# Optimization experiments

Measured on AMD Instinct MI355X. Metric: run time of the kernel, lower is better.

The kernel has to match this reference:

```python
"""Hybrid decoder trunk layer: macaron SwiGLU FFN pair around a parallel-branch token mixer.

The two mixers are a causal multi-scale pooling mixer and sliding-window GQA with
attention sinks, QK-norm and a T5 relative-position bias. Their outputs are merged by
Griffin-style per-channel sigmoid gates and passed through one output projection. Every
sub-layer is adaLN-modulated by a per-sequence conditioning vector c.

Inputs:  x (BATCH, SEQ, D_MODEL) float32, c (BATCH, D_MODEL) float32, per-layer weights
         with a leading DEPTH axis, and one relative-bias table (32, N_HEADS) shared by all layers.
Output:  (BATCH, SEQ, D_MODEL)
"""
import jax, jax.numpy as jnp
from jax import lax
import numpy as np

D_MODEL = 2048
BATCH = 1
SEQ = 8192
DEPTH = 1

N_SUB = 3
D_FF = 5632
POOL_WINDOWS = (2, 4, 8, 16)
POOL_GROUPS = len(POOL_WINDOWS)
POOL_GROUP_W = D_MODEL // 8
POOL_W = POOL_GROUPS * POOL_GROUP_W
HEAD_DIM = 64
N_HEADS = 16
N_KV_HEADS = 2
GQA_GROUP = N_HEADS // N_KV_HEADS
WINDOW = 128
BLK = 128
NUM_BUCKETS = 32
MAX_EXACT = NUM_BUCKETS // 2
REL_MAX_DIST = 128
EPS = 1e-6
NEG_INF = -1e30
IN_SPLITS = (POOL_W, N_HEADS * HEAD_DIM, N_KV_HEADS * HEAD_DIM, N_KV_HEADS * HEAD_DIM, D_MODEL, D_MODEL)
IN_W = sum(IN_SPLITS)


def rms_norm(x, g):
    xf = x.astype(jnp.float32)
    y = xf * lax.rsqrt(jnp.mean(xf * xf, axis=-1, keepdims=True) + EPS)
    return (y * g.astype(jnp.float32)).astype(x.dtype)


def modulate(h, shift, scale):
    return h * (1 + scale) + shift


def swiglu(h, w_gu, w_down):
    g, u = jnp.split(h @ w_gu, 2, axis=-1)
    return (jax.nn.silu(g) * u) @ w_down


def multiscale_pool(u, pool_mix, pool_scale):
    """u: (B, S, POOL_W). Each group: causal trailing mean over w positions (cumsum form),
    minus the token, then per-group linear map and per-channel scale."""
    B, S, _ = u.shape
    uf = u.astype(jnp.float32).reshape(B, S, POOL_GROUPS, POOL_GROUP_W)
    cs = jnp.pad(jnp.cumsum(uf, axis=1), ((0, 0), (1, 0), (0, 0), (0, 0)))
    t1 = np.arange(1, S + 1)
    outs = []
    for gi, w in enumerate(POOL_WINDOWS):
        lo = np.maximum(t1 - w, 0)
        cnt = np.minimum(t1, w).astype(np.float32)[None, :, None]
        win_sum = cs[:, 1:, gi] - cs[:, lo, gi]
        outs.append(win_sum / cnt - uf[:, :, gi])
    pooled = jnp.stack(outs, axis=2).astype(u.dtype)
    mixed = jnp.einsum('bsgc,gcd->bsgd', pooled, pool_mix)
    return mixed.reshape(B, S, POOL_W) * pool_scale


def rel_bucket_band():
    """T5 causal bucket index for query-local ql (BLK) vs band key j (2*BLK)."""
    ql = np.arange(BLK)[:, None]
    j = np.arange(2 * BLK)[None, :]
    n = np.clip(BLK + ql - j, 0, None)
    nf = np.maximum(n, 1).astype(np.float32)
    large = MAX_EXACT + (np.log(nf / MAX_EXACT) / np.log(REL_MAX_DIST / MAX_EXACT)
                         * (NUM_BUCKETS - MAX_EXACT)).astype(np.int32)
    large = np.minimum(large, NUM_BUCKETS - 1)
    return np.where(n < MAX_EXACT, n, large).astype(np.int32)


def band_mask(nb):
    qpos = (np.arange(nb)[:, None, None] * BLK + np.arange(BLK)[None, :, None])
    kpos = ((np.arange(nb)[:, None, None] - 1) * BLK + np.arange(2 * BLK)[None, None, :])
    dist = qpos - kpos
    return (dist >= 0) & (dist < WINDOW) & (kpos >= 0)


def swa_sink_attention(q, k, v, q_gain, k_gain, sinks, rel_bias):
    """q: (B,S,H,hd); k,v: (B,S,KV,hd). Causal sliding-window GQA in banded 128-blocks with
    per-head sink logits, QK-RMSNorm and T5 bias. Returns (B, S, H*hd)."""
    B, S = q.shape[:2]
    nb = S // BLK
    q = rms_norm(q, q_gain)
    k = rms_norm(k, k_gain)
    qb = q.reshape(B, nb, BLK, N_KV_HEADS, GQA_GROUP, HEAD_DIM)

    def band(t):
        tb = t.reshape(B, nb, BLK, N_KV_HEADS, HEAD_DIM)
        prev = jnp.pad(tb, ((0, 0), (1, 0), (0, 0), (0, 0), (0, 0)))[:, :nb]
        return jnp.concatenate([prev, tb], axis=2)

    kband, vband = band(k), band(v)
    logits = jnp.einsum('bnqkgd,bnjkd->bnkgqj', qb, kband).astype(jnp.float32) * (HEAD_DIM ** -0.5)
    bias = rel_bias.astype(jnp.float32)[rel_bucket_band()]
    bias = jnp.transpose(bias, (2, 0, 1)).reshape(N_KV_HEADS, GQA_GROUP, BLK, 2 * BLK)
    logits = logits + bias
    mask = band_mask(nb)[None, :, None, None]
    logits = jnp.where(mask, logits, NEG_INF)
    sink = jnp.broadcast_to(sinks.astype(jnp.float32).reshape(1, 1, N_KV_HEADS, GQA_GROUP, 1, 1),
                            logits.shape[:-1] + (1,))
    p = jax.nn.softmax(jnp.concatenate([logits, sink], axis=-1), axis=-1)[..., :-1]
    out = jnp.einsum('bnkgqj,bnjkd->bnqkgd', p.astype(v.dtype), vband)
    return out.reshape(B, S, N_HEADS * HEAD_DIM)


def setup_inputs(seed: int = 0) -> dict:
    key = jax.random.key(seed)
    ks = jax.random.split(key, 24)
    L = DEPTH

    def dense(k, shape, fan_in):
        return jax.random.normal(k, shape, jnp.float32) * (fan_in ** -0.5)

    def gain(k, shape, s=0.05):
        return 1.0 + s * jax.random.normal(k, shape, jnp.float32)

    return {
        "x": jax.random.normal(ks[0], (BATCH, SEQ, D_MODEL), jnp.float32),
        "c": jax.random.normal(ks[1], (BATCH, D_MODEL), jnp.float32),
        "w_ada": dense(ks[2], (L, D_MODEL, 3 * N_SUB * D_MODEL), D_MODEL),
        "b_ada": 0.02 * jax.random.normal(ks[3], (L, 3 * N_SUB * D_MODEL), jnp.float32),
        "g_ffn1": gain(ks[4], (L, D_MODEL)),
        "w_ffn1_gu": dense(ks[5], (L, D_MODEL, 2 * D_FF), D_MODEL),
        "w_ffn1_down": dense(ks[6], (L, D_FF, D_MODEL), D_FF),
        "g_mix": gain(ks[7], (L, D_MODEL)),
        "w_in": dense(ks[8], (L, D_MODEL, IN_W), D_MODEL),
        "pool_mix": dense(ks[9], (L, POOL_GROUPS, POOL_GROUP_W, POOL_GROUP_W), POOL_GROUP_W),
        "pool_scale": gain(ks[10], (L, POOL_W), 0.1),
        "w_pool_up": dense(ks[11], (L, POOL_W, D_MODEL), POOL_W),
        "q_gain": gain(ks[12], (L, HEAD_DIM)),
        "k_gain": gain(ks[13], (L, HEAD_DIM)),
        "sinks": jax.random.normal(ks[14], (L, N_HEADS), jnp.float32),
        "rel_bias": 0.5 * jax.random.normal(ks[15], (NUM_BUCKETS, N_HEADS), jnp.float32),
        "w_attn_up": dense(ks[16], (L, N_HEADS * HEAD_DIM, D_MODEL), N_HEADS * HEAD_DIM),
        "w_o": dense(ks[17], (L, D_MODEL, D_MODEL), D_MODEL),
        "g_ffn2": gain(ks[18], (L, D_MODEL)),
        "w_ffn2_gu": dense(ks[19], (L, D_MODEL, 2 * D_FF), D_MODEL),
        "w_ffn2_down": dense(ks[20], (L, D_FF, D_MODEL), D_FF),
    }


def reference(x, c, w_ada, b_ada, g_ffn1, w_ffn1_gu, w_ffn1_down, g_mix, w_in, pool_mix,
              pool_scale, w_pool_up, q_gain, k_gain, sinks, rel_bias, w_attn_up, w_o,
              g_ffn2, w_ffn2_gu, w_ffn2_down):
    B, S, D = x.shape
    split_idx = [int(s) for s in np.cumsum(IN_SPLITS)[:-1]]
    for l in range(DEPTH):
        mod = (jax.nn.silu(c) @ w_ada[l] + b_ada[l]).reshape(B, 3 * N_SUB, 1, D)

        h = modulate(rms_norm(x, g_ffn1[l]), mod[:, 0], mod[:, 1])
        x = x + 0.5 * mod[:, 2] * swiglu(h, w_ffn1_gu[l], w_ffn1_down[l])

        h = modulate(rms_norm(x, g_mix[l]), mod[:, 3], mod[:, 4])
        z = h @ w_in[l]
        u_pool, q, k, v, ga, gb = jnp.split(z, split_idx, axis=-1)
        y_pool = multiscale_pool(u_pool, pool_mix[l], pool_scale[l]) @ w_pool_up[l]
        y_attn = swa_sink_attention(
            q.reshape(B, S, N_HEADS, HEAD_DIM),
            k.reshape(B, S, N_KV_HEADS, HEAD_DIM),
            v.reshape(B, S, N_KV_HEADS, HEAD_DIM),
            q_gain[l], k_gain[l], sinks[l], rel_bias) @ w_attn_up[l]
        merged = jax.nn.sigmoid(ga) * y_pool + jax.nn.sigmoid(gb) * y_attn
        x = x + mod[:, 5] * (merged @ w_o[l])

        h = modulate(rms_norm(x, g_ffn2[l]), mod[:, 6], mod[:, 7])
        x = x + 0.5 * mod[:, 8] * swiglu(h, w_ffn2_gu[l], w_ffn2_down[l])
    return x
```

## Files before the change

kernel.hip:

```cpp
#include <hip/hip_runtime.h>
#include <cstdio>
#include <cstdint>


#ifndef PHASE_MASK
#define PHASE_MASK 0xFFFF
#endif
#define LAS __attribute__((address_space(3)))
typedef unsigned short bf16;
typedef short bf16x8 __attribute__((ext_vector_type(8)));
typedef short s16x4 __attribute__((ext_vector_type(4)));
typedef float f32x4 __attribute__((ext_vector_type(4)));
typedef float f32x2 __attribute__((ext_vector_type(2)));
typedef unsigned u32x4 __attribute__((ext_vector_type(4)));
typedef unsigned u32x2 __attribute__((ext_vector_type(2)));
typedef __bf16 bf16x2_t __attribute__((ext_vector_type(2)));

__device__ __forceinline__ unsigned pk2(float lo, float hi) { f32x2 v = {lo, hi}; bf16x2_t b = __builtin_convertvector(v, bf16x2_t); return __builtin_bit_cast(unsigned, b); }
__device__ __forceinline__ float bflo(unsigned w) { return __uint_as_float(w << 16); }
__device__ __forceinline__ float bfhi(unsigned w) { return __uint_as_float(w & 0xffff0000u); }
__device__ __forceinline__ float sigmoid_f(float x) { return __builtin_amdgcn_rcpf(1.f + __builtin_amdgcn_exp2f(-1.4426950408889634f * x)); }

constexpr int S = 8192, D = 2048, FF = 5632, INW = 6400, PW = 1024, AW = 1024, KVW = 128, NH = 16, HD = 64;
constexpr int LDP = D + 64;
constexpr int NMOD = 9 * D;
constexpr float EPS = 1e-6f;
constexpr float LOG2E = 1.4426950408889634f;

constexpr size_t MiB = 1u << 20;
constexpr size_t WS_CTL = 0, CTL_ZERO_BYTES = 64 * 1024;
constexpr size_t WS_MODP = 1 * MiB;
constexpr size_t WS_MOD = 2 * MiB + 512 * 1024;
constexpr size_t WS_BWIN = WS_MOD + 128 * 1024, WS_BWGU = WS_MOD + 192 * 1024;
constexpr size_t WS_ROWP = 3 * MiB;
constexpr size_t WS_BPIN = 4 * MiB;
constexpr size_t WS_BPGU = 5 * MiB;
constexpr size_t WS_WGU1 = 8 * MiB;
constexpr size_t WS_WD1 = WS_WGU1 + 46 * MiB;
constexpr size_t WS_WIN = WS_WD1 + 22 * MiB;
constexpr size_t WS_WPM = WS_WIN + 26 * MiB;
constexpr size_t WS_WPU = WS_WPM + 1 * MiB;
constexpr size_t WS_WAU = WS_WPU + 4 * MiB;
constexpr size_t WS_WO = WS_WAU + 4 * MiB;
constexpr size_t WS_WGU2 = WS_WO + 9 * MiB;
constexpr size_t WS_WD2 = WS_WGU2 + 46 * MiB;
constexpr size_t WS_H = WS_WD2 + 22 * MiB;
constexpr size_t WS_BIG = WS_H + 34 * MiB;
constexpr size_t WS_ACT = WS_BIG;
constexpr size_t WS_U = WS_BIG;
constexpr size_t WS_Q = WS_U + 32 * MiB;
constexpr size_t WS_K = WS_Q + 16 * MiB;
constexpr size_t WS_V = WS_K + 2 * MiB;
constexpr size_t WS_GA = WS_V + 2 * MiB;
constexpr size_t WS_GB = WS_GA + 32 * MiB;
constexpr size_t WS_POOLED = WS_GB + 32 * MiB;
constexpr size_t WS_MIXED = WS_POOLED + 16 * MiB;
constexpr size_t WS_ATT = WS_MIXED + 16 * MiB;
constexpr size_t WS_MERGED = WS_ATT + 16 * MiB;
constexpr size_t WS_HX = WS_MERGED + 34 * MiB;
constexpr size_t WS_END = WS_HX + 34 * MiB;
static_assert(WS_ACT + (size_t)S * FF * 2 <= WS_END, "act fits in the big region");
constexpr int CW_BAR = 1024, CW_QHEAD = 8192, CW_CVDONE = 8256, CW_PANEL = 12288;

namespace pg8 {
constexpr int BM = 256, BK = 64, HALF = 128, HTB = HALF * BK * 2, STAGE_BYTES = 8 * HTB, NXCD = 8, WGM = 8;
__device__ __forceinline__ int lds_byte(int r, int c) { const int st = (r >> 4) * 2 + (c >> 5), rr = r & 15, cc = c & 31, ob = rr * 64 + cc * 2; return st * 1024 + (ob ^ (((ob >> 9) & 1) << 5)); }
__device__ __forceinline__ void stage_rc(int b, int& R, int& C) { const int st = b / 1024, sb = b % 1024, swz = sb ^ (((sb >> 9) & 1) << 5); R = (st >> 1) * 16 + swz / 64; C = (st & 1) * 32 + (swz % 64) / 2; }
__device__ __forceinline__ int perm32(int rho) { const int n = rho >> 4, i = rho & 15; return 8 * (i >> 2) + 4 * n + (i & 3); }

struct Unit { int pm, pn, kind, rowbase, halfm; const char* A; const char* B; };

struct Sched {
    int split_round, split_mod;
    int nM, nN, nwg, G, c, dual, r_lo, r_hi, mode;
    const char *A0, *B0, *A1, *B1; size_t a_tile, b_tile, a_pn;
// ... 183 lines not shown
        for (int bj = 0; bj < 2; ++bj)
#pragma unroll
            for (int n = 0; n < 2; ++n) { gv[bj][n] = *(const f32x4*)(gate + col0 + bj * HALF + 4 * n) * gsc;
                if constexpr (NEXT) an[bj][n] = *(const f32x4*)(gn + col0 + bj * HALF + 4 * n) * (*(const f32x4*)(scn + col0 + bj * HALF + 4 * n) + 1.0f); }
#pragma unroll
        for (int ai = 0; ai < 2; ++ai)
#pragma unroll
            for (int m = 0; m < 4; ++m) { const int row = row0 + ai * HALF + m * 16; const size_t off = (size_t)row * D + col0; float ss = 0.f;
#pragma unroll
                for (int bj = 0; bj < 2; ++bj) {
                    const f32x4 b0 = *(const f32x4*)(base + off + bj * HALF), b1 = *(const f32x4*)(base + off + bj * HALF + 4);
                    const f32x4 x0 = b0 + gv[bj][0] * acc[ai][bj][m][0], x1 = b1 + gv[bj][1] * acc[ai][bj][m][1];
                    *(f32x4*)(out + off + bj * HALF) = x0; *(f32x4*)(out + off + bj * HALF + 4) = x1;
                    if constexpr (NEXT) {
                        ss += ((x0[0] * x0[0] + x0[1] * x0[1]) + (x0[2] * x0[2] + x0[3] * x0[3])) + ((x1[0] * x1[0] + x1[1] * x1[1]) + (x1[2] * x1[2] + x1[3] * x1[3]));
                        *(u32x4*)(XA + (size_t)row * LDP + col0 + bj * HALF) = pack8(x0 * an[bj][0], x1 * an[bj][1]); } }
                if constexpr (NEXT) { ss += __shfl_xor(ss, 16); ss += __shfl_xor(ss, 32); if (fq == 0) rowpart[(size_t)row * 32 + u.pn * 4 + wc] = ss; }
                if (m & 1) asm volatile("" ::: "memory"); }
        return false;
    }
};
struct EpiIn {
    float* U; bf16* Q; bf16* Kb; bf16* Vb; bf16* GA; bf16* GB; const float* rowpart; const float* bias;
    __device__ __forceinline__ bool operator()(AccRef acc, const Unit& u, int wr, int wc, int fr, int fq) const {
        const int row0 = u.rowbase + wr * 64 + fr, cw = wc * 32 + 8 * fq; const int pn = u.pn;
        apply_rs_bias(acc, rowpart, u.rowbase + wr * 64, fr, bias, pn * BM + cw, u.halfm);
        if (pn < 4) {
#pragma unroll
            for (int ai = 0; ai < 2; ++ai) if (!(ai == 1 && u.halfm))
#pragma unroll
                for (int m = 0; m < 4; ++m) { float* rp = U + (size_t)(row0 + ai * HALF + m * 16) * PW + pn * BM + cw;
// ... 59 lines not shown
#pragma unroll
            for (int m = 0; m < 4; ++m)
#pragma unroll
                for (int bj = 0; bj < 2; ++bj) w[m][bj] = *(const u32x4*)(G + (size_t)(row0 + ai * HALF + m * 16) * D + col0 + bj * HALF);
#pragma unroll
            for (int m = 0; m < 4; ++m)
#pragma unroll
                for (int bj = 0; bj < 2; ++bj) { const u32x4 wv = w[m][bj];
                    const f32x4 g0 = {bflo(wv.x), bfhi(wv.x), bflo(wv.y), bfhi(wv.y)}, g1 = {bflo(wv.z), bfhi(wv.z), bflo(wv.w), bfhi(wv.w)};
                    if (first) {
#pragma unroll
                        for (int j = 0; j < 4; ++j) { acc[ai][bj][m][0][j] *= g0[j]; acc[ai][bj][m][1][j] *= g1[j]; } }
                    else { f32x4 o0, o1;
#pragma unroll
                        for (int j = 0; j < 4; ++j) { o0[j] = acc[ai][bj][m][0][j] * g0[j]; o1[j] = acc[ai][bj][m][1][j] * g1[j]; }
                        *(u32x4*)(O + (size_t)(row0 + ai * HALF + m * 16) * LDP + col0 + bj * HALF) = pack8(o0, o1); } }
            asm volatile("" ::: "memory"); }
        return first;
    }
};
}

constexpr int RING_BYTES = 131072;
constexpr int MISC_OFF = RING_BYTES + 320;
constexpr int TAB_OFF = RING_BYTES + 1024;
constexpr int LDS_BYTES = 163840;

#define XB_TMO      128
#define XB_XCNT(j)  (256  + 64 * (j))
#define XB_XSUB(j)  (1280 + 64 * (j))
#define XB_XGEN(j)  (2304 + 64 * (j))
// ... 127 lines not shown
        *(u32x4*)(c.WT + (size_t)(c.dst_row0 + n) * c.ldt + c.k0 + 8 * cc) = o; }
    LDS_WAIT(); asm volatile("" ::: "memory");
}
__device__ __forceinline__ int in_row(int n0) { if (n0 < 2304) return n0; const int o = n0 - 2304, g = o >= D ? 1 : 0, jj = o - g * D; return 2304 + (jj >> 7) * 256 + g * 128 + (jj & 127); }
__device__ __forceinline__ int gu_row(int n0) { const int half = n0 >= FF ? 1 : 0, jj = n0 - half * FF; return (jj >> 7) * 256 + half * 128 + (jj & 127); }

struct Ptrs {
    const float *x, *c, *w_ada, *b_ada, *g_ffn1, *w_gu1, *w_d1, *g_mix, *w_in, *pool_mix, *pool_scale, *w_pu, *q_gain, *k_gain, *sinks, *rel_bias, *w_au, *w_o, *g_ffn2, *w_gu2, *w_d2;
    float* out; unsigned char* ws;
};

__device__ __forceinline__ CvItem cv_desc(const Ptrs& P, int r, const LAS float* sh3, const LAS float* sh6) {
    unsigned char* ws = P.ws; CvItem c; c.bpart = nullptr; c.sh = sh3;
    constexpr int I_GU = (D / 64) * (2 * FF / 32), I_DN = (FF / 64) * (D / 32), I_IN = (D / 64) * (INW / 32), I_PM = 4 * (256 / 64) * (256 / 32), I_UP = (1024 / 64) * (D / 32);
    if (r < I_GU) { const int nblk = 2 * FF / 32, kb = r / nblk, nb = r % nblk;
        c.W = P.w_gu1; c.N = 2 * FF; c.WT = (bf16*)(ws + WS_WGU1); c.ldt = LDP; c.dst_row0 = gu_row(nb * 32); c.k0 = kb * 64; c.n0 = nb * 32; return c; }
    r -= I_GU;
    if (r < I_GU) { const int nblk = 2 * FF / 32, kb = r / nblk, nb = r % nblk;
        c.W = P.w_gu2; c.N = 2 * FF; c.WT = (bf16*)(ws + WS_WGU2); c.ldt = LDP; c.dst_row0 = gu_row(nb * 32); c.k0 = kb * 64; c.n0 = nb * 32; c.sh = sh6; c.bpart = (float*)(ws + WS_BPGU) + (size_t)kb * (2 * FF); return c; }
    r -= I_GU;
    if (r < 2 * I_DN) { const bool second = r >= I_DN; if (second) r -= I_DN; const int nblk = D / 32, kb = r / nblk, nb = r % nblk;
        c.W = second ? P.w_d2 : P.w_d1; c.N = D; c.WT = (bf16*)(ws + (second ? WS_WD2 : WS_WD1)); c.ldt = FF; c.dst_row0 = nb * 32; c.k0 = kb * 64; c.n0 = nb * 32; return c; }
    r -= 2 * I_DN;
    if (r < I_IN) { const int nblk = INW / 32, kb = r / nblk, nb = r % nblk;
        c.W = P.w_in; c.N = INW; c.WT = (bf16*)(ws + WS_WIN); c.ldt = LDP; c.dst_row0 = in_row(nb * 32); c.k0 = kb * 64; c.n0 = nb * 32; c.bpart = (float*)(ws + WS_BPIN) + (size_t)kb * INW; return c; }
    r -= I_IN;
    if (r < I_PM) { const int g = r / 32, rr = r % 32, kb = rr / 8, nb = rr % 8;
        c.W = P.pool_mix + (size_t)g * 65536; c.N = 256; c.WT = (bf16*)(ws + WS_WPM) + (size_t)g * 65536; c.ldt = 256; c.dst_row0 = nb * 32; c.k0 = kb * 64; c.n0 = nb * 32; return c; }
    r -= I_PM;
    if (r < 2 * I_UP) { const bool second = r >= I_UP; if (second) r -= I_UP; const int nblk = D / 32, kb = r / nblk, nb = r % nblk;
        c.W = second ? P.w_au : P.w_pu; c.N = D; c.WT = (bf16*)(ws + (second ? WS_WAU : WS_WPU)); c.ldt = 1024; c.dst_row0 = nb * 32; c.k0 = kb * 64; c.n0 = nb * 32; return c; }
    r -= 2 * I_UP;
    { const int nblk = D / 32, kb = r / nblk, nb = r % nblk;
        c.W = P.w_o; c.N = D; c.WT = (bf16*)(ws + WS_WO); c.ldt = LDP; c.dst_row0 = nb * 32; c.k0 = kb * 64; c.n0 = nb * 32; return c; }
}
constexpr int CV_I_GU1 = (D / 64) * (2 * FF / 32);
constexpr int CV_NITEMS = 2 * CV_I_GU1 + 2 * (FF / 64) * (D / 32) + (D / 64) * (INW / 32) + 4 * (256 / 64) * (256 / 32) + 2 * (1024 / 64) * (D / 32) + (D / 64) * (D / 32);
__device__ __forceinline__ void convert_weights(const Ptrs& P, LAS unsigned char* lds, int lo, int hi, int gw, int NGW, int wave, int lane, const LAS float* sh3, const LAS float* sh6) {
    LAS float* scr = (LAS float*)(lds + wave * 16384);
    f32x4 va[8], vb[8], vc[8];
    int it = lo + gw;
    if (it >= hi) return;
    CvItem ia = cv_desc(P, it, sh3, sh6), ib = ia, ic = ia;
    cv_load(ia, va, lane);
    bool hb = (it + NGW) < hi, hc = (it + 2 * NGW) < hi;
    if (hb) { ib = cv_desc(P, it + NGW, sh3, sh6); cv_load(ib, vb, lane); }
    if (hc) { ic = cv_desc(P, it + 2 * NGW, sh3, sh6); cv_load(ic, vc, lane); }
#pragma unroll 1
    for (;;) {
// ... 11 lines not shown
}

__device__ __forceinline__ void normmod_phase(const float* src, const LAS float* ta, const LAS float* tb, bf16* dst, int gw, int NGW, int lane) {
    f32x4 av[8], bv[8];
#pragma unroll
    for (int j = 0; j < 8; ++j) { const int col = 4 * lane + 256 * j; av[j] = *(const LAS f32x4*)(ta + col); bv[j] = *(const LAS f32x4*)(tb + col); }
    for (int m = gw; m < S; m += 2 * NGW) {
        const int m2 = m + NGW;
        const f32x4* xr = (const f32x4*)(src + (size_t)m * D) + lane; const f32x4* xr2 = (const f32x4*)(src + (size_t)m2 * D) + lane;
        f32x4 v[8], v2[8]; float ss = 0.f, ss2 = 0.f;
#pragma unroll
        for (int j = 0; j < 8; ++j) { v[j] = __builtin_nontemporal_load(xr + 64 * j); v2[j] = __builtin_nontemporal_load(xr2 + 64 * j); }
#pragma unroll
        for (int j = 0; j < 8; ++j) { ss += (v[j][0] * v[j][0] + v[j][1] * v[j][1]) + (v[j][2] * v[j][2] + v[j][3] * v[j][3]); ss2 += (v2[j][0] * v2[j][0] + v2[j][1] * v2[j][1]) + (v2[j][2] * v2[j][2] + v2[j][3] * v2[j][3]); }
        const float rstd = 1.0f / sqrtf(wave_sum(ss) * (1.0f / D) + EPS), rstd2 = 1.0f / sqrtf(wave_sum(ss2) * (1.0f / D) + EPS);
        u32x2* o8 = (u32x2*)(dst + (size_t)m * LDP) + lane; u32x2* o82 = (u32x2*)(dst + (size_t)m2 * LDP) + lane;
#pragma unroll
        for (int j = 0; j < 8; ++j) { const f32x4 o = v[j] * rstd * av[j] + bv[j]; u32x2 w; w.x = pk2(o[0], o[1]); w.y = pk2(o[2], o[3]); o8[64 * j] = w;
            const f32x4 o2 = v2[j] * rstd2 * av[j] + bv[j]; u32x2 w2; w2.x = pk2(o2[0], o2[1]); w2.y = pk2(o2[2], o2[3]); o82[64 * j] = w2; }
    }
}
__device__ __forceinline__ void bias_reduce(const float* bpin, const float* bpgu, float* bwin, float* bwgu) {
    const int t = (int)blockIdx.x * 512 + (int)threadIdx.x;
    if (t < INW) { float s = 0.f;
#pragma unroll 8
        for (int kb = 0; kb < 32; ++kb) s += bpin[(size_t)kb * INW + t];
        bwin[t] = s; }
    else if (t < INW + 2 * FF) { const int n = t - INW; float s = 0.f;
#pragma unroll 8
        for (int kb = 0; kb < 32; ++kb) s += bpgu[(size_t)kb * (2 * FF) + n];
        bwgu[n] = s; }
// ... 3 lines not shown
    const int tid = threadIdx.x, cq = tid & 63, rc = tid >> 6, r0 = pm * 256 + rc * 32, col = g * 256 + cq * 4, w = 2 << g;
    const float* up = U + col;
    f32x4 sum = {0.f, 0.f, 0.f, 0.f};
    for (int i = 1; i < w; ++i) { const int r = r0 - i; if (r >= 0) sum += *(const f32x4*)(up + (size_t)r * PW); }
    for (int r = r0; r < r0 + 32; ++r) {
        const f32x4 cur = *(const f32x4*)(up + (size_t)r * PW);
        sum += cur;
        const float inv = 1.0f / (float)((r + 1) < w ? (r + 1) : w);
        const f32x4 o = sum * inv - cur;
        u32x2 pw; pw.x = pk2(o[0], o[1]); pw.y = pk2(o[2], o[3]);
        *(u32x2*)(pooled + (size_t)r * PW + col) = pw;
        const int ro = r - w + 1; if (ro >= 0) sum -= *(const f32x4*)(up + (size_t)ro * PW);
    }
}

constexpr int AT_KS = 0, AT_KROW = 144, AT_VT = 256 * 144, AT_VROW = 528, AT_BT = AT_VT + 64 * 528;
__device__ __forceinline__ int t5_bucket(int n) {
    if (n < 16) return n;
    int b = 16;
    b += (n >= 19) + (n >= 21) + (n >= 24) + (n >= 27) + (n >= 31) + (n >= 35) + (n >= 40) + (n >= 46) + (n >= 52) + (n >= 59) + (n >= 67) + (n >= 77) + (n >= 87) + (n >= 99) + (n >= 113);
    return b;
}
__device__ __forceinline__ void attn_unit(int nb, int h, const bf16* Q, const bf16* Kb, const bf16* Vb, bf16* O, const float* q_gain, const float* k_gain, const float* sinks, const float* rel_bias, LAS unsigned char* lds) {
    const int tid = threadIdx.x, lane = tid & 63, w = __builtin_amdgcn_readfirstlane(tid >> 6), c = lane & 15, g = lane >> 4;
    const int kvh = h >> 3;
    {
        const int row = tid >> 1, half = tid & 1; const int kpos = (nb - 1) * 128 + row;
        u32x4 kr[4], vr[4];
        if (kpos >= 0) {
            const u32x4* kp = (const u32x4*)(Kb + (size_t)kpos * KVW + kvh * 64 + half * 32); const u32x4* vp = (const u32x4*)(Vb + (size_t)kpos * KVW + kvh * 64 + half * 32);
#pragma unroll
// ... 5 lines not shown
        float kf[32]; float ss = 0.f;
#pragma unroll
        for (int i = 0; i < 4; ++i)
#pragma unroll
            for (int e = 0; e < 4; ++e) { const unsigned wd = kr[i][e]; kf[8 * i + 2 * e] = bflo(wd); kf[8 * i + 2 * e + 1] = bfhi(wd); }
#pragma unroll
        for (int i = 0; i < 32; ++i) ss += kf[i] * kf[i];
        ss += __shfl_xor(ss, 1);
        const float rstd = 1.0f / sqrtf(ss * (1.0f / 64.0f) + EPS);
        LAS unsigned char* kdst = lds + AT_KS + row * AT_KROW + half * 64;
#pragma unroll
        for (int i = 0; i < 4; ++i) { u32x4 o;
#pragma unroll
            for (int e = 0; e < 4; ++e) { const int d = half * 32 + 8 * i + 2 * e; o[e] = pk2(kf[8 * i + 2 * e] * rstd * k_gain[d], kf[8 * i + 2 * e + 1] * rstd * k_gain[d + 1]); }
            *(LAS u32x4*)(kdst + 16 * i) = o; }
#pragma unroll
        for (int i = 0; i < 4; ++i)
#pragma unroll
            for (int e = 0; e < 4; ++e) { const int d = half * 32 + 8 * i + 2 * e; const unsigned wd = vr[i][e];
                *(LAS unsigned short*)(lds + AT_VT + d * AT_VROW + row * 2) = (unsigned short)(wd & 0xffffu);
                *(LAS unsigned short*)(lds + AT_VT + (d + 1) * AT_VROW + row * 2) = (unsigned short)(wd >> 16); }
        if (tid < 128) ((LAS float*)(lds + AT_BT))[tid] = rel_bias[t5_bucket(tid) * NH + h] * LOG2E;
    }
    const int qrow = nb * 128 + w * 16 + c;
    bf16x8 qf[2];
    {
        const u32x4 q0 = *(const u32x4*)(Q + (size_t)qrow * AW + h * 64 + 8 * g), q1 = *(const u32x4*)(Q + (size_t)qrow * AW + h * 64 + 32 + 8 * g);
        float f0[8], f1[8]; float ss = 0.f;
#pragma unroll
        for (int e = 0; e < 4; ++e) { f0[2 * e] = bflo(q0[e]); f0[2 * e + 1] = bfhi(q0[e]); f1[2 * e] = bflo(q1[e]); f1[2 * e + 1] = bfhi(q1[e]); }
#pragma unroll
        for (int e = 0; e < 8; ++e) ss += f0[e] * f0[e] + f1[e] * f1[e];
        ss += __shfl_xor(ss, 16); ss += __shfl_xor(ss, 32);
        const float rs = (1.0f / sqrtf(ss * (1.0f / 64.0f) + EPS)) * (0.125f * LOG2E);
        u32x4 p0, p1;
#pragma unroll
// ... 23 lines not shown
        }
        sv[kb] = a;
    }
    mx = fmaxf(mx, __shfl_xor(mx, 16)); mx = fmaxf(mx, __shfl_xor(mx, 32));
    float lsum = 0.f;
#pragma unroll
    for (int kb = 0; kb < 9; ++kb)
#pragma unroll
        for (int r = 0; r < 4; ++r) { const float p = __builtin_amdgcn_exp2f(sv[kb][r] - mx); sv[kb][r] = p; lsum += p; }
    lsum += __shfl_xor(lsum, 16); lsum += __shfl_xor(lsum, 32);
    lsum += __builtin_amdgcn_exp2f(sink2 - mx);
    const float inv = 1.0f / lsum;
    f32x4 oacc[4];
#pragma unroll
    for (int db = 0; db < 4; ++db) oacc[db] = (f32x4){0.f, 0.f, 0.f, 0.f};
#pragma unroll
    for (int ks = 0; ks < 5; ++ks) {
        u32x4 pw; pw.x = pk2(sv[2 * ks][0], sv[2 * ks][1]); pw.y = pk2(sv[2 * ks][2], sv[2 * ks][3]);
        if (ks < 4) { pw.z = pk2(sv[2 * ks + 1][0], sv[2 * ks + 1][1]); pw.w = pk2(sv[2 * ks + 1][2], sv[2 * ks + 1][3]); } else { pw.z = 0u; pw.w = 0u; }
        const bf16x8 pf = __builtin_bit_cast(bf16x8, pw);
        const int kb0 = w + 2 * ks, kb1r = w + 2 * ks + 1, kb1 = kb1r > 15 ? 15 : kb1r;
#pragma unroll
        for (int db = 0; db < 4; ++db) {
            const LAS unsigned char* vrow = lds + AT_VT + (16 * db + c) * AT_VROW;
            const u32x2 lo = *(const LAS u32x2*)(vrow + (16 * kb0 + 4 * g) * 2), hi = *(const LAS u32x2*)(vrow + (16 * kb1 + 4 * g) * 2);
            const u32x4 vw = {lo.x, lo.y, hi.x, hi.y};
            oacc[db] = __builtin_amdgcn_mfma_f32_16x16x32_bf16(__builtin_bit_cast(bf16x8, vw), pf, oacc[db], 0, 0, 0);
        }
    }
#pragma unroll
    for (int db = 0; db < 4; ++db) { u32x2 ow; ow.x = pk2(oacc[db][0] * inv, oacc[db][1] * inv); ow.y = pk2(oacc[db][2] * inv, oacc[db][3] * inv);
        *(u32x2*)(O + (size_t)qrow * AW + h * 64 + 16 * db + 4 * g) = ow; }
    LDS_WAIT(); __syncthreads();
}

struct Args { const float* in[21]; float* out; unsigned char* ws; };
__global__ void __launch_bounds__(512, 2) mega_fwd(Args args) {
    extern __shared__ __attribute__((aligned(16))) unsigned char lds_raw[];
    LAS unsigned char* lds = (LAS unsigned char*)lds_raw;
    const int tid = threadIdx.x, lane = tid & 63, wave = __builtin_amdgcn_readfirstlane(tid >> 6);
    const int G = gridDim.x, bx = blockIdx.x;
// ... 24 lines not shown
        { const int col = 4 * tid; const f32x4 shv = mod_vec4(modp, P.b_ada, 0, col), scv = mod_vec4(modp, P.b_ada, 1, col), g = *(const f32x4*)(P.g_ffn1 + col);
          *(LAS f32x4*)(ta + col) = g * (scv + 1.0f); *(LAS f32x4*)(tb + col) = shv;
 }
        LDS_WAIT(); __syncthreads();
        normmod_phase(P.x, ta, tb, Hb, gw, NGW, lane);
        LDS_WAIT(); __syncthreads();
        convert_weights(P, lds, 0, CV_I_GU1, gw, NGW, wave, lane, nullptr, nullptr);
    }
    GRID_BAR();
    if ((PHASE_MASK >> 2) & 1) {
        const int kslot = ((bx >> 3) * 6) >> 5;
        LAS float* sh3 = (LAS float*)(lds + TAB_OFF); LAS float* sh6 = sh3 + D;
        *(LAS f32x4*)(sh3 + 4 * tid) = *(const f32x4*)(mod + 3 * D + 4 * tid); *(LAS f32x4*)(sh6 + 4 * tid) = *(const f32x4*)(mod + 6 * D + 4 * tid);
        LDS_WAIT(); __syncthreads();
        pg8::EpiSwiglu<false> E{ACT, FF, nullptr, nullptr};
        if (kslot > 0) { pg8::Sched Sc; Sc.init(S, 2 * FF, G, bx, Hb, ws + WS_WGU1, LDP, LDP); Sc.mode = 1; Sc.split_round = 5; Sc.split_mod = 128; Sc.r_hi = kslot;
            pg8::gemm_phase<pg8::EpiSwiglu<false>, true, true>(lds, D, LDP, LDP, Sc, E, ctl + CW_PANEL); }
        convert_weights(P, lds, CV_I_GU1, CV_NITEMS, gw, NGW, wave, lane, sh3, sh6);
        asm volatile("s_waitcnt vmcnt(0)" ::: "memory"); __syncthreads();
        if (tid == 0) { __builtin_amdgcn_fence(__ATOMIC_RELEASE, "agent"); asm volatile("s_waitcnt vmcnt(0)" ::: "memory");
            __hip_atomic_fetch_add(ctl + CW_CVDONE, 1u, __ATOMIC_RELAXED, __HIP_MEMORY_SCOPE_AGENT); }
        { pg8::Sched Sc; Sc.init(S, 2 * FF, G, bx, Hb, ws + WS_WGU1, LDP, LDP); Sc.mode = 1; Sc.split_round = 5; Sc.split_mod = 128; Sc.r_lo = kslot;
            pg8::gemm_phase<pg8::EpiSwiglu<false>, true, true>(lds, D, LDP, LDP, Sc, E, ctl + CW_PANEL); }
    }
    if ((PHASE_MASK >> 3) & 1) {
        pg8::Sched Sc; Sc.init(S, D, G, bx, ACT, ws + WS_WD1, FF, FF); Sc.mode = 2; pg8::EpiResid<true, true> E{P.x, P.out, mod + 2 * D, P.g_mix, mod + 4 * D, HX, rowp};
        wait_counter_ge(ctl + CW_CVDONE, (unsigned)G);
        bias_reduce((const float*)(ws + WS_BPIN), (const float*)(ws + WS_BPGU), bwin, bwgu);
        { pg8::Unit u0; (void)Sc.next(0, u0); wait_counter_ge(ctl + CW_PANEL + 64 * u0.pm, 44u * 8u * 2u); }
        pg8::gemm_phase<pg8::EpiResid<true, true>, false>(lds, FF, FF, FF, Sc, E);
    }
    GRID_BAR();
    if ((PHASE_MASK >> 4) & 1) {
        pg8::Sched Sc; Sc.init(S, INW, G, bx, HX, ws + WS_WIN, LDP, LDP); Sc.r_hi = 3; pg8::EpiIn E{Ub, Qb, Kb, Vb, GA, GB, rowp, bwin};
        pg8::gemm_phase<pg8::EpiIn, true>(lds, D, LDP, LDP, Sc, E);
    }
    GRID_BAR();
    if ((PHASE_MASK >> 5) & 1) {
        if (bx < 64) {
            pg8::Sched Sc; Sc.init(S, INW, G, bx, HX, ws + WS_WIN, LDP, LDP); Sc.r_lo = 3; Sc.split_round = 3; Sc.split_mod = 32; pg8::EpiIn E{Ub, Qb, Kb, Vb, GA, GB, rowp, bwin};
            pg8::gemm_phase<pg8::EpiIn, true>(lds, D, LDP, LDP, Sc, E);
        } else if (bx < 192) {
            pg8::Sched Sc; Sc.init(S, PW, 128, bx - 64, POOLED, ws + WS_WPM, PW, 256, 256 * 2);
            pg8::Unit u0; (void)Sc.next(0, u0);
            pooled_tile(Ub, POOLED, u0.pm, u0.pn);
            asm volatile("s_waitcnt vmcnt(0)" ::: "memory"); __syncthreads();
            if (tid == 0) { __builtin_amdgcn_fence(__ATOMIC_ACQUIRE, "agent"); asm volatile("s_waitcnt vmcnt(0)" ::: "memory"); }
            __syncthreads();
            pg8::EpiPoolMix E{MIXED, P.pool_scale};
            pg8::gemm_phase<pg8::EpiPoolMix, false>(lds, 256, PW, 256, Sc, E);
        }
        for (;;) {
            if (tid == 0) MISC[0] = __hip_atomic_fetch_add(ctl + CW_QHEAD, 1u, __ATOMIC_RELAXED, __HIP_MEMORY_SCOPE_AGENT);
            __syncthreads();
            const int uid = (int)MISC[0];
            __syncthreads();
            if (uid >= 1024) break;
            const int hh = uid & 7, grp = uid >> 3, kvh = grp & 1, nb = grp >> 1;
            attn_unit(nb, kvh * 8 + hh, Qb, Kb, Vb, ATT, P.q_gain, P.k_gain, P.sinks, P.rel_bias, lds);
        }
    }
    GRID_BAR();
    if ((PHASE_MASK >> 6) & 1) {
        pg8::Sched Sc; Sc.init(S, D, G, bx, MIXED, ws + WS_WPU, PW, PW, 0, ATT, ws + WS_WAU); pg8::EpiMerge E{GA, GB, MERGED};
        pg8::gemm_phase<pg8::EpiMerge, false>(lds, PW, PW, PW, Sc, E);
    }
    GRID_BAR();
    if ((PHASE_MASK >> 7) & 1) {
        pg8::Sched Sc; Sc.init(S, D, G, bx, MERGED, ws + WS_WO, LDP, LDP); pg8::EpiResid<true, false> E{P.out, P.out, mod + 5 * D, P.g_ffn2, mod + 7 * D, Hb, rowp};
        pg8::gemm_phase<pg8::EpiResid<true, false>, false>(lds, D, LDP, LDP, Sc, E);
    }
    GRID_BAR();
    if ((PHASE_MASK >> 8) & 1) {
        pg8::Sched Sc; Sc.init(S, 2 * FF, G, bx, Hb, ws + WS_WGU2, LDP, LDP); Sc.mode = 1; Sc.split_round = 5; Sc.split_mod = 128; pg8::EpiSwiglu<true> E{ACT, FF, rowp, bwgu};
        pg8::gemm_phase<pg8::EpiSwiglu<true>, true, true>(lds, D, LDP, LDP, Sc, E, ctl + CW_PANEL + 32 * 64);
    }
    if ((PHASE_MASK >> 9) & 1) {
        pg8::Sched Sc; Sc.init(S, D, G, bx, ACT, ws + WS_WD2, FF, FF); Sc.mode = 2; pg8::EpiResid<false, true> E{P.out, P.out, mod + 8 * D, nullptr, nullptr, nullptr, nullptr};
        { pg8::Unit u0; (void)Sc.next(0, u0); wait_counter_ge(ctl + CW_PANEL + 32 * 64 + 64 * u0.pm, 44u * 8u * 2u); }
        pg8::gemm_phase<pg8::EpiResid<false, true>, false>(lds, FF, FF, FF, Sc, E);
    }
#undef GRID_BAR
}

extern "C" void kernel_launch(void* const* d_in, const int* in_sizes, int n_in, void* d_out, int out_size, void* d_ws, size_t ws_size, hipStream_t stream) {
    static int grid = 0;
    if (grid == 0) {
        if (n_in != 21 || in_sizes[0] != S * D || out_size != S * D || ws_size < WS_END) { fprintf(stderr, "kernel_launch: unexpected shapes (n_in %d, in0 %d, out %d, ws %zu < %zu)\n", n_in, n_in > 0 ? in_sizes[0] : -1, out_size, ws_size, (size_t)WS_END); grid = -1; return; }
        int dev = 0, cus = 0, per_cu = 0;
        if (hipGetDevice(&dev) != hipSuccess || hipDeviceGetAttribute(&cus, hipDeviceAttributeMultiprocessorCount, dev) != hipSuccess) { grid = -1; return; }
// ... 16 lines not shown
```

Baseline: 1.397 ms.

## Drop padded row stride and use transposing LDS reads for attention V

Removes the padded leading dimension (D+64) from the bf16 activation and transposed-weight buffers so they use a dense stride of D. The workspace offsets shrink to match. The attention unit now stores V row-major in LDS with vector writes, replacing the scalar transposed stores. It then reads V fragments with ds_read_tr16_b64 transposing loads, cutting LDS store instructions and bank-conflicting scalar writes. The padding was likely there to avoid channel or bank conflicts in the GEMM loads, so dense strides may reintroduce them.

```diff
diff --git a/kernel.hip b/kernel.hip
--- a/kernel.hip
+++ b/kernel.hip
@@ -22,7 +22,6 @@
 __device__ __forceinline__ float sigmoid_f(float x) { return __builtin_amdgcn_rcpf(1.f + __builtin_amdgcn_exp2f(-1.4426950408889634f * x)); }
 
 constexpr int S = 8192, D = 2048, FF = 5632, INW = 6400, PW = 1024, AW = 1024, KVW = 128, NH = 16, HD = 64;
-constexpr int LDP = D + 64;
 constexpr int NMOD = 9 * D;
 constexpr float EPS = 1e-6f;
 constexpr float LOG2E = 1.4426950408889634f;
@@ -36,16 +35,16 @@
 constexpr size_t WS_BPIN = 4 * MiB;
 constexpr size_t WS_BPGU = 5 * MiB;
 constexpr size_t WS_WGU1 = 8 * MiB;
-constexpr size_t WS_WD1 = WS_WGU1 + 46 * MiB;
+constexpr size_t WS_WD1 = WS_WGU1 + 44 * MiB;
 constexpr size_t WS_WIN = WS_WD1 + 22 * MiB;
-constexpr size_t WS_WPM = WS_WIN + 26 * MiB;
+constexpr size_t WS_WPM = WS_WIN + 25 * MiB;
 constexpr size_t WS_WPU = WS_WPM + 1 * MiB;
 constexpr size_t WS_WAU = WS_WPU + 4 * MiB;
 constexpr size_t WS_WO = WS_WAU + 4 * MiB;
-constexpr size_t WS_WGU2 = WS_WO + 9 * MiB;
-constexpr size_t WS_WD2 = WS_WGU2 + 46 * MiB;
+constexpr size_t WS_WGU2 = WS_WO + 8 * MiB;
+constexpr size_t WS_WD2 = WS_WGU2 + 44 * MiB;
 constexpr size_t WS_H = WS_WD2 + 22 * MiB;
-constexpr size_t WS_BIG = WS_H + 34 * MiB;
+constexpr size_t WS_BIG = WS_H + 32 * MiB;
 constexpr size_t WS_ACT = WS_BIG;
 constexpr size_t WS_U = WS_BIG;
 constexpr size_t WS_Q = WS_U + 32 * MiB;
@@ -57,8 +56,8 @@
 constexpr size_t WS_MIXED = WS_POOLED + 16 * MiB;
 constexpr size_t WS_ATT = WS_MIXED + 16 * MiB;
 constexpr size_t WS_MERGED = WS_ATT + 16 * MiB;
-constexpr size_t WS_HX = WS_MERGED + 34 * MiB;
-constexpr size_t WS_END = WS_HX + 34 * MiB;
+constexpr size_t WS_HX = WS_MERGED + 32 * MiB;
+constexpr size_t WS_END = WS_HX + 32 * MiB;
 static_assert(WS_ACT + (size_t)S * FF * 2 <= WS_END, "act fits in the big region");
 constexpr int CW_BAR = 1024, CW_QHEAD = 8192, CW_CVDONE = 8256, CW_PANEL = 12288;
 
@@ -272,7 +271,7 @@
                     *(f32x4*)(out + off + bj * HALF) = x0; *(f32x4*)(out + off + bj * HALF + 4) = x1;
                     if constexpr (NEXT) {
                         ss += ((x0[0] * x0[0] + x0[1] * x0[1]) + (x0[2] * x0[2] + x0[3] * x0[3])) + ((x1[0] * x1[0] + x1[1] * x1[1]) + (x1[2] * x1[2] + x1[3] * x1[3]));
-                        *(u32x4*)(XA + (size_t)row * LDP + col0 + bj * HALF) = pack8(x0 * an[bj][0], x1 * an[bj][1]); } }
+                        *(u32x4*)(XA + off + bj * HALF) = pack8(x0 * an[bj][0], x1 * an[bj][1]); } }
                 if constexpr (NEXT) { ss += __shfl_xor(ss, 16); ss += __shfl_xor(ss, 32); if (fq == 0) rowpart[(size_t)row * 32 + u.pn * 4 + wc] = ss; }
                 if (m & 1) asm volatile("" ::: "memory"); }
         return false;
@@ -362,7 +361,7 @@
                     else { f32x4 o0, o1;
 #pragma unroll
                         for (int j = 0; j < 4; ++j) { o0[j] = acc[ai][bj][m][0][j] * g0[j]; o1[j] = acc[ai][bj][m][1][j] * g1[j]; }
-                        *(u32x4*)(O + (size_t)(row0 + ai * HALF + m * 16) * LDP + col0 + bj * HALF) = pack8(o0, o1); } }
+                        *(u32x4*)(O + (size_t)(row0 + ai * HALF + m * 16) * D + col0 + bj * HALF) = pack8(o0, o1); } }
             asm volatile("" ::: "memory"); }
         return first;
     }
@@ -520,16 +519,16 @@
     unsigned char* ws = P.ws; CvItem c; c.bpart = nullptr; c.sh = sh3;
     constexpr int I_GU = (D / 64) * (2 * FF / 32), I_DN = (FF / 64) * (D / 32), I_IN = (D / 64) * (INW / 32), I_PM = 4 * (256 / 64) * (256 / 32), I_UP = (1024 / 64) * (D / 32);
     if (r < I_GU) { const int nblk = 2 * FF / 32, kb = r / nblk, nb = r % nblk;
-        c.W = P.w_gu1; c.N = 2 * FF; c.WT = (bf16*)(ws + WS_WGU1); c.ldt = LDP; c.dst_row0 = gu_row(nb * 32); c.k0 = kb * 64; c.n0 = nb * 32; return c; }
+        c.W = P.w_gu1; c.N = 2 * FF; c.WT = (bf16*)(ws + WS_WGU1); c.ldt = D; c.dst_row0 = gu_row(nb * 32); c.k0 = kb * 64; c.n0 = nb * 32; return c; }
     r -= I_GU;
     if (r < I_GU) { const int nblk = 2 * FF / 32, kb = r / nblk, nb = r % nblk;
-        c.W = P.w_gu2; c.N = 2 * FF; c.WT = (bf16*)(ws + WS_WGU2); c.ldt = LDP; c.dst_row0 = gu_row(nb * 32); c.k0 = kb * 64; c.n0 = nb * 32; c.sh = sh6; c.bpart = (float*)(ws + WS_BPGU) + (size_t)kb * (2 * FF); return c; }
+        c.W = P.w_gu2; c.N = 2 * FF; c.WT = (bf16*)(ws + WS_WGU2); c.ldt = D; c.dst_row0 = gu_row(nb * 32); c.k0 = kb * 64; c.n0 = nb * 32; c.sh = sh6; c.bpart = (float*)(ws + WS_BPGU) + (size_t)kb * (2 * FF); return c; }
     r -= I_GU;
     if (r < 2 * I_DN) { const bool second = r >= I_DN; if (second) r -= I_DN; const int nblk = D / 32, kb = r / nblk, nb = r % nblk;
         c.W = second ? P.w_d2 : P.w_d1; c.N = D; c.WT = (bf16*)(ws + (second ? WS_WD2 : WS_WD1)); c.ldt = FF; c.dst_row0 = nb * 32; c.k0 = kb * 64; c.n0 = nb * 32; return c; }
     r -= 2 * I_DN;
     if (r < I_IN) { const int nblk = INW / 32, kb = r / nblk, nb = r % nblk;
-        c.W = P.w_in; c.N = INW; c.WT = (bf16*)(ws + WS_WIN); c.ldt = LDP; c.dst_row0 = in_row(nb * 32); c.k0 = kb * 64; c.n0 = nb * 32; c.bpart = (float*)(ws + WS_BPIN) + (size_t)kb * INW; return c; }
+        c.W = P.w_in; c.N = INW; c.WT = (bf16*)(ws + WS_WIN); c.ldt = D; c.dst_row0 = in_row(nb * 32); c.k0 = kb * 64; c.n0 = nb * 32; c.bpart = (float*)(ws + WS_BPIN) + (size_t)kb * INW; return c; }
     r -= I_IN;
     if (r < I_PM) { const int g = r / 32, rr = r % 32, kb = rr / 8, nb = rr % 8;
         c.W = P.pool_mix + (size_t)g * 65536; c.N = 256; c.WT = (bf16*)(ws + WS_WPM) + (size_t)g * 65536; c.ldt = 256; c.dst_row0 = nb * 32; c.k0 = kb * 64; c.n0 = nb * 32; return c; }
@@ -538,7 +537,7 @@
         c.W = second ? P.w_au : P.w_pu; c.N = D; c.WT = (bf16*)(ws + (second ? WS_WAU : WS_WPU)); c.ldt = 1024; c.dst_row0 = nb * 32; c.k0 = kb * 64; c.n0 = nb * 32; return c; }
     r -= 2 * I_UP;
     { const int nblk = D / 32, kb = r / nblk, nb = r % nblk;
-        c.W = P.w_o; c.N = D; c.WT = (bf16*)(ws + WS_WO); c.ldt = LDP; c.dst_row0 = nb * 32; c.k0 = kb * 64; c.n0 = nb * 32; return c; }
+        c.W = P.w_o; c.N = D; c.WT = (bf16*)(ws + WS_WO); c.ldt = D; c.dst_row0 = nb * 32; c.k0 = kb * 64; c.n0 = nb * 32; return c; }
 }
 constexpr int CV_I_GU1 = (D / 64) * (2 * FF / 32);
 constexpr int CV_NITEMS = 2 * CV_I_GU1 + 2 * (FF / 64) * (D / 32) + (D / 64) * (INW / 32) + 4 * (256 / 64) * (256 / 32) + 2 * (1024 / 64) * (D / 32) + (D / 64) * (D / 32);
@@ -580,7 +579,7 @@
 #pragma unroll
         for (int j = 0; j < 8; ++j) { ss += (v[j][0] * v[j][0] + v[j][1] * v[j][1]) + (v[j][2] * v[j][2] + v[j][3] * v[j][3]); ss2 += (v2[j][0] * v2[j][0] + v2[j][1] * v2[j][1]) + (v2[j][2] * v2[j][2] + v2[j][3] * v2[j][3]); }
         const float rstd = 1.0f / sqrtf(wave_sum(ss) * (1.0f / D) + EPS), rstd2 = 1.0f / sqrtf(wave_sum(ss2) * (1.0f / D) + EPS);
-        u32x2* o8 = (u32x2*)(dst + (size_t)m * LDP) + lane; u32x2* o82 = (u32x2*)(dst + (size_t)m2 * LDP) + lane;
+        u32x2* o8 = (u32x2*)(dst + (size_t)m * D) + lane; u32x2* o82 = (u32x2*)(dst + (size_t)m2 * D) + lane;
 #pragma unroll
         for (int j = 0; j < 8; ++j) { const f32x4 o = v[j] * rstd * av[j] + bv[j]; u32x2 w; w.x = pk2(o[0], o[1]); w.y = pk2(o[2], o[3]); o8[64 * j] = w;
             const f32x4 o2 = v2[j] * rstd2 * av[j] + bv[j]; u32x2 w2; w2.x = pk2(o2[0], o2[1]); w2.y = pk2(o2[2], o2[3]); o82[64 * j] = w2; }
@@ -614,7 +613,8 @@
     }
 }
 
-constexpr int AT_KS = 0, AT_KROW = 144, AT_VT = 256 * 144, AT_VROW = 528, AT_BT = AT_VT + 64 * 528;
+constexpr int AT_KS = 0, AT_KROW = 144, AT_VT = 256 * 144, AT_VROW = 160, AT_BT = AT_VT + 256 * 160;
+typedef short at_v4i16 __attribute__((ext_vector_type(4)));
 __device__ __forceinline__ int t5_bucket(int n) {
     if (n < 16) return n;
     int b = 16;
@@ -650,12 +650,9 @@
 #pragma unroll
             for (int e = 0; e < 4; ++e) { const int d = half * 32 + 8 * i + 2 * e; o[e] = pk2(kf[8 * i + 2 * e] * rstd * k_gain[d], kf[8 * i + 2 * e + 1] * rstd * k_gain[d + 1]); }
             *(LAS u32x4*)(kdst + 16 * i) = o; }
-#pragma unroll
-        for (int i = 0; i < 4; ++i)
-#pragma unroll
-            for (int e = 0; e < 4; ++e) { const int d = half * 32 + 8 * i + 2 * e; const unsigned wd = vr[i][e];
-                *(LAS unsigned short*)(lds + AT_VT + d * AT_VROW + row * 2) = (unsigned short)(wd & 0xffffu);
-                *(LAS unsigned short*)(lds + AT_VT + (d + 1) * AT_VROW + row * 2) = (unsigned short)(wd >> 16); }
+        LAS unsigned char* vdst = lds + AT_VT + row * AT_VROW + half * 64;
+#pragma unroll
+        for (int i = 0; i < 4; ++i) *(LAS u32x4*)(vdst + 16 * i) = vr[i];
         if (tid < 128) ((LAS float*)(lds + AT_BT))[tid] = rel_bias[t5_bucket(tid) * NH + h] * LOG2E;
     }
     const int qrow = nb * 128 + w * 16 + c;
@@ -709,6 +706,7 @@
     f32x4 oacc[4];
 #pragma unroll
     for (int db = 0; db < 4; ++db) oacc[db] = (f32x4){0.f, 0.f, 0.f, 0.f};
+    LAS unsigned char* vtr = lds + AT_VT + (4 * g + (c >> 2)) * AT_VROW + 8 * (c & 3);
 #pragma unroll
     for (int ks = 0; ks < 5; ++ks) {
         u32x4 pw; pw.x = pk2(sv[2 * ks][0], sv[2 * ks][1]); pw.y = pk2(sv[2 * ks][2], sv[2 * ks][3]);
@@ -717,9 +715,9 @@
         const int kb0 = w + 2 * ks, kb1r = w + 2 * ks + 1, kb1 = kb1r > 15 ? 15 : kb1r;
 #pragma unroll
         for (int db = 0; db < 4; ++db) {
-            const LAS unsigned char* vrow = lds + AT_VT + (16 * db + c) * AT_VROW;
-            const u32x2 lo = *(const LAS u32x2*)(vrow + (16 * kb0 + 4 * g) * 2), hi = *(const LAS u32x2*)(vrow + (16 * kb1 + 4 * g) * 2);
-            const u32x4 vw = {lo.x, lo.y, hi.x, hi.y};
+            const at_v4i16 lo = __builtin_amdgcn_ds_read_tr16_b64_v4i16((LAS at_v4i16*)(vtr + kb0 * (16 * AT_VROW) + 32 * db)), hi = __builtin_amdgcn_ds_read_tr16_b64_v4i16((LAS at_v4i16*)(vtr + kb1 * (16 * AT_VROW) + 32 * db));
+            const u32x2 l2 = __builtin_bit_cast(u32x2, lo), h2 = __builtin_bit_cast(u32x2, hi);
+            const u32x4 vw = {l2.x, l2.y, h2.x, h2.y};
             oacc[db] = __builtin_amdgcn_mfma_f32_16x16x32_bf16(__builtin_bit_cast(bf16x8, vw), pf, oacc[db], 0, 0, 0);
         }
     }
@@ -774,14 +772,14 @@
         *(LAS f32x4*)(sh3 + 4 * tid) = *(const f32x4*)(mod + 3 * D + 4 * tid); *(LAS f32x4*)(sh6 + 4 * tid) = *(const f32x4*)(mod + 6 * D + 4 * tid);
         LDS_WAIT(); __syncthreads();
         pg8::EpiSwiglu<false> E{ACT, FF, nullptr, nullptr};
-        if (kslot > 0) { pg8::Sched Sc; Sc.init(S, 2 * FF, G, bx, Hb, ws + WS_WGU1, LDP, LDP); Sc.mode = 1; Sc.split_round = 5; Sc.split_mod = 128; Sc.r_hi = kslot;
-            pg8::gemm_phase<pg8::EpiSwiglu<false>, true, true>(lds, D, LDP, LDP, Sc, E, ctl + CW_PANEL); }
+        if (kslot > 0) { pg8::Sched Sc; Sc.init(S, 2 * FF, G, bx, Hb, ws + WS_WGU1, D, D); Sc.mode = 1; Sc.split_round = 5; Sc.split_mod = 128; Sc.r_hi = kslot;
+            pg8::gemm_phase<pg8::EpiSwiglu<false>, true, true>(lds, D, D, D, Sc, E, ctl + CW_PANEL); }
         convert_weights(P, lds, CV_I_GU1, CV_NITEMS, gw, NGW, wave, lane, sh3, sh6);
         asm volatile("s_waitcnt vmcnt(0)" ::: "memory"); __syncthreads();
         if (tid == 0) { __builtin_amdgcn_fence(__ATOMIC_RELEASE, "agent"); asm volatile("s_waitcnt vmcnt(0)" ::: "memory");
             __hip_atomic_fetch_add(ctl + CW_CVDONE, 1u, __ATOMIC_RELAXED, __HIP_MEMORY_SCOPE_AGENT); }
-        { pg8::Sched Sc; Sc.init(S, 2 * FF, G, bx, Hb, ws + WS_WGU1, LDP, LDP); Sc.mode = 1; Sc.split_round = 5; Sc.split_mod = 128; Sc.r_lo = kslot;
-            pg8::gemm_phase<pg8::EpiSwiglu<false>, true, true>(lds, D, LDP, LDP, Sc, E, ctl + CW_PANEL); }
+        { pg8::Sched Sc; Sc.init(S, 2 * FF, G, bx, Hb, ws + WS_WGU1, D, D); Sc.mode = 1; Sc.split_round = 5; Sc.split_mod = 128; Sc.r_lo = kslot;
+            pg8::gemm_phase<pg8::EpiSwiglu<false>, true, true>(lds, D, D, D, Sc, E, ctl + CW_PANEL); }
     }
     if ((PHASE_MASK >> 3) & 1) {
         pg8::Sched Sc; Sc.init(S, D, G, bx, ACT, ws + WS_WD1, FF, FF); Sc.mode = 2; pg8::EpiResid<true, true> E{P.x, P.out, mod + 2 * D, P.g_mix, mod + 4 * D, HX, rowp};
@@ -792,14 +790,14 @@
     }
     GRID_BAR();
     if ((PHASE_MASK >> 4) & 1) {
-        pg8::Sched Sc; Sc.init(S, INW, G, bx, HX, ws + WS_WIN, LDP, LDP); Sc.r_hi = 3; pg8::EpiIn E{Ub, Qb, Kb, Vb, GA, GB, rowp, bwin};
-        pg8::gemm_phase<pg8::EpiIn, true>(lds, D, LDP, LDP, Sc, E);
+        pg8::Sched Sc; Sc.init(S, INW, G, bx, HX, ws + WS_WIN, D, D); Sc.r_hi = 3; pg8::EpiIn E{Ub, Qb, Kb, Vb, GA, GB, rowp, bwin};
+        pg8::gemm_phase<pg8::EpiIn, true>(lds, D, D, D, Sc, E);
     }
     GRID_BAR();
     if ((PHASE_MASK >> 5) & 1) {
         if (bx < 64) {
-            pg8::Sched Sc; Sc.init(S, INW, G, bx, HX, ws + WS_WIN, LDP, LDP); Sc.r_lo = 3; Sc.split_round = 3; Sc.split_mod = 32; pg8::EpiIn E{Ub, Qb, Kb, Vb, GA, GB, rowp, bwin};
-            pg8::gemm_phase<pg8::EpiIn, true>(lds, D, LDP, LDP, Sc, E);
+            pg8::Sched Sc; Sc.init(S, INW, G, bx, HX, ws + WS_WIN, D, D); Sc.r_lo = 3; Sc.split_round = 3; Sc.split_mod = 32; pg8::EpiIn E{Ub, Qb, Kb, Vb, GA, GB, rowp, bwin};
+            pg8::gemm_phase<pg8::EpiIn, true>(lds, D, D, D, Sc, E);
         } else if (bx < 192) {
             pg8::Sched Sc; Sc.init(S, PW, 128, bx - 64, POOLED, ws + WS_WPM, PW, 256, 256 * 2);
             pg8::Unit u0; (void)Sc.next(0, u0);
@@ -827,13 +825,13 @@
     }
     GRID_BAR();
     if ((PHASE_MASK >> 7) & 1) {
-        pg8::Sched Sc; Sc.init(S, D, G, bx, MERGED, ws + WS_WO, LDP, LDP); pg8::EpiResid<true, false> E{P.out, P.out, mod + 5 * D, P.g_ffn2, mod + 7 * D, Hb, rowp};
-        pg8::gemm_phase<pg8::EpiResid<true, false>, false>(lds, D, LDP, LDP, Sc, E);
+        pg8::Sched Sc; Sc.init(S, D, G, bx, MERGED, ws + WS_WO, D, D); pg8::EpiResid<true, false> E{P.out, P.out, mod + 5 * D, P.g_ffn2, mod + 7 * D, Hb, rowp};
+        pg8::gemm_phase<pg8::EpiResid<true, false>, false>(lds, D, D, D, Sc, E);
     }
     GRID_BAR();
     if ((PHASE_MASK >> 8) & 1) {
-        pg8::Sched Sc; Sc.init(S, 2 * FF, G, bx, Hb, ws + WS_WGU2, LDP, LDP); Sc.mode = 1; Sc.split_round = 5; Sc.split_mod = 128; pg8::EpiSwiglu<true> E{ACT, FF, rowp, bwgu};
-        pg8::gemm_phase<pg8::EpiSwiglu<true>, true, true>(lds, D, LDP, LDP, Sc, E, ctl + CW_PANEL + 32 * 64);
+        pg8::Sched Sc; Sc.init(S, 2 * FF, G, bx, Hb, ws + WS_WGU2, D, D); Sc.mode = 1; Sc.split_round = 5; Sc.split_mod = 128; pg8::EpiSwiglu<true> E{ACT, FF, rowp, bwgu};
+        pg8::gemm_phase<pg8::EpiSwiglu<true>, true, true>(lds, D, D, D, Sc, E, ctl + CW_PANEL + 32 * 64);
     }
     if ((PHASE_MASK >> 9) & 1) {
         pg8::Sched Sc; Sc.init(S, D, G, bx, ACT, ws + WS_WD2, FF, FF); Sc.mode = 2; pg8::EpiResid<false, true> E{P.out, P.out, mod + 8 * D, nullptr, nullptr, nullptr, nullptr};
```

Measured after the change: 1.393 ms. About the same (-0.3%).
